# Kernel tuning notes

Hardware: AMD Instinct MI355X
Metric: run time of the kernel (lower is better)

## Reference

```python
"""One layer of a hybrid diffusion / flow-matching backbone, run for two request groups with shared weights.

Trunk layer (pre-RMSNorm, adaLN modulation, plain residual adds):
  h = RMSNorm(x) * (1 + scale1) + shift1
  x = x + gate1 * W_o( sigmoid(za) * GQA_attn(h) + sigmoid(zr) * HGRN2_bidir(h) )
  h = RMSNorm(x) * (1 + scale2) + shift2
  x = x + gate2 * ConvFFN(h)
with one combined input projection feeding both token mixers and both merge gates.
Context tokens are modulated by c_ctx and read only context; latent tokens are modulated by c,
attend in one softmax to all latent keys (2-D axial rotary) plus all cached context keys, and
start each HGRN2 direction scan from that direction's final context state.

Inputs:
  x_prompt   (BATCH, SEQ, D_MODEL)            context tokens of new requests
  x_sample   (DEC_BATCH, DEC_SEQ, D_MODEL)    noisy latent tokens (grid width GRID_W)
  c          (DEC_BATCH, D_MODEL)             conditioning vector of the denoising requests
  cache_k    (DEC_BATCH, DEPTH, PAST_LEN, N_KV_HEADS, HEAD_DIM)  normalised context keys
  cache_v    (DEC_BATCH, DEPTH, PAST_LEN, N_KV_HEADS, HEAD_DIM)  context values
  state_hgrn (DEC_BATCH, DEPTH, 2, R_HEADS, R_DK, R_DV)          final context HGRN2 state [fwd, bwd]
  c_ctx (D_MODEL,) and the layer weights.
Outputs (tuple):
  y_prompt       (BATCH, SEQ, D_MODEL)
  y_sample       (DEC_BATCH, DEC_SEQ, D_MODEL)
  new_cache_k    (BATCH, DEPTH, SEQ, N_KV_HEADS, HEAD_DIM)
  new_cache_v    (BATCH, DEPTH, SEQ, N_KV_HEADS, HEAD_DIM)
  new_state_hgrn (BATCH, DEPTH, 2, R_HEADS, R_DK, R_DV)
"""
import jax, jax.numpy as jnp
from jax import lax
import numpy as np

D_MODEL = 1024
BATCH = 16
SEQ = 256
DEPTH = 1
DEC_BATCH = 8
DEC_SEQ = 2048
PAST_LEN = 512

GRID_W = 64
HEAD_DIM = 64
N_HEADS = D_MODEL // HEAD_DIM
N_KV_HEADS = N_HEADS // 4
KV_GROUP = N_HEADS // N_KV_HEADS
ROPE_THETA = 10000.0
Q_BLOCK = 128
R_DK = 128
R_HEADS = D_MODEL // R_DK
R_DV = D_MODEL // R_HEADS
CHUNK = 64
D_FF = 2816
EPS = 1e-6
ATT_W = N_HEADS * HEAD_DIM
KV_W = N_KV_HEADS * HEAD_DIM
REC_K = R_HEADS * R_DK
REC_V = R_HEADS * R_DV
IN_WIDTHS = (ATT_W, KV_W, KV_W, REC_K, REC_K, REC_K, REC_V, REC_V, D_MODEL, D_MODEL)
IN_W = sum(IN_WIDTHS)
IN_SPLITS = tuple(int(s) for s in np.cumsum(IN_WIDTHS)[:-1])


def rmsnorm(x, gain):
    xf = x.astype(jnp.float32)
    y = xf * lax.rsqrt(jnp.mean(xf * xf, axis=-1, keepdims=True) + EPS)
    return (y * gain.astype(jnp.float32)).astype(x.dtype)


def axial_angles(n_tokens):
    rows = n_tokens // GRID_W
    row = jnp.repeat(jnp.arange(rows, dtype=jnp.float32), GRID_W)
    col = jnp.tile(jnp.arange(GRID_W, dtype=jnp.float32), rows)
    half = HEAD_DIM // 2
    inv_freq = 1.0 / (ROPE_THETA ** (jnp.arange(0, half, 2, dtype=jnp.float32) / half))
    return row[:, None] * inv_freq, col[:, None] * inv_freq


def _rotate(xa, ang):
    x1, x2 = jnp.split(xa, 2, axis=-1)
    cos = jnp.cos(ang)[None, :, None, :]
    sin = jnp.sin(ang)[None, :, None, :]
    return jnp.concatenate([x1 * cos - x2 * sin, x1 * sin + x2 * cos], axis=-1)


def apply_axial_rope(x, ang_row, ang_col):
    xf = x.astype(jnp.float32)
    half = HEAD_DIM // 2
    return jnp.concatenate([_rotate(xf[..., :half], ang_row), _rotate(xf[..., half:], ang_col)], axis=-1).astype(x.dtype)


def block_attention(q, k, v):
    B, Lq = q.shape[0], q.shape[1]
    nb = Lq // Q_BLOCK
    qb = q.reshape(B, nb, Q_BLOCK, N_KV_HEADS, KV_GROUP, HEAD_DIM).transpose(1, 0, 2, 3, 4, 5)
    kf = k.astype(jnp.float32)
    vf = v.astype(jnp.float32)
    scale = HEAD_DIM ** -0.5

    def one_block(qblk):
        s = jnp.einsum("bqkgd,bskd->bkgqs", qblk.astype(jnp.float32), kf) * scale
        p = jax.nn.softmax(s, axis=-1)
        return jnp.einsum("bkgqs,bskd->bqkgd", p, vf)

    o = lax.map(one_block, qb)
    return o.transpose(1, 0, 2, 3, 4, 5).reshape(B, Lq, ATT_W).astype(q.dtype)


def chunk_recurrence(q, k, v, g, s0):
    B, L, H, _ = q.shape
    DV = v.shape[-1]
    nc = L // CHUNK

    def to_chunks(a):
        return a.reshape(B, nc, CHUNK, H, a.shape[-1]).transpose(1, 0, 3, 2, 4)

    causal = jnp.tril(jnp.ones((CHUNK, CHUNK), jnp.float32))

    def step(S, inp):
        qc, kc, vc, gc = inp
        b = jnp.cumsum(gc, axis=2)
        b_last = b[:, :, -1:, :]
        q_dec = qc * jnp.exp(b)
        k_dec = kc * jnp.exp(-b)
        scores = jnp.einsum("bhtk,bhsk->bhts", q_dec, k_dec) * causal
        o = jnp.einsum("bhts,bhsv->bhtv", scores, vc) + jnp.einsum("bhtk,bhkv->bhtv", q_dec, S)
        S_new = jnp.exp(b_last[:, :, 0, :])[..., None] * S + jnp.einsum("bhsk,bhsv->bhkv", kc * jnp.exp(b_last - b), vc)
        return S_new, o

    S_fin, o = lax.scan(step, s0.astype(jnp.float32), (to_chunks(q), to_chunks(k), to_chunks(v), to_chunks(g)))
    return o.transpose(1, 0, 3, 2, 4).reshape(B, L, H, DV), S_fin


def token_mixer(h, w_in, w_o, q_gain, k_gain, r_gain, lb, ang_row, ang_col, ctx_k, ctx_v, s0_fwd, s0_bwd):
    B, L, _ = h.shape
    f32 = jnp.float32
    aq, ak, av, rq, rf_fwd, rf_bwd, ri, rg, za, zr = jnp.split(h @ w_in, IN_SPLITS, axis=-1)
    q = rmsnorm(aq.reshape(B, L, N_HEADS, HEAD_DIM), q_gain)
    k = rmsnorm(ak.reshape(B, L, N_KV_HEADS, HEAD_DIM), k_gain)
    v = av.reshape(B, L, N_KV_HEADS, HEAD_DIM)
    if ctx_k is None:
        k_all, v_all = k, v
    else:
        q = apply_axial_rope(q, ang_row, ang_col)
        k = apply_axial_rope(k, ang_row, ang_col)
        k_all = jnp.concatenate([k, ctx_k.astype(k.dtype)], axis=1)
        v_all = jnp.concatenate([v, ctx_v.astype(v.dtype)], axis=1)
    attn = block_attention(q, k_all, v_all)
    rqf = jax.nn.silu(rq.astype(f32)).reshape(B, L, R_HEADS, R_DK) * (R_DK ** -0.5)
    rif = ri.astype(f32).reshape(B, L, R_HEADS, R_DV)

    def gates(zf, lb_d):
        f = lb_d + (1.0 - lb_d) * jax.nn.sigmoid(zf.astype(f32).reshape(B, L, R_HEADS, R_DK))
        return 1.0 - f, jnp.log(f)

    k_f, g_f = gates(rf_fwd, lb[0])
    k_b, g_b = gates(rf_bwd, lb[1])
    if s0_fwd is None:
        s0_fwd = jnp.zeros((B, R_HEADS, R_DK, R_DV), f32)
        s0_bwd = jnp.zeros((B, R_HEADS, R_DK, R_DV), f32)
    o_f, S_f = chunk_recurrence(rqf, k_f, rif, g_f, s0_fwd)
    o_b, S_b = chunk_recurrence(rqf[:, ::-1], k_b[:, ::-1], rif[:, ::-1], g_b[:, ::-1], s0_bwd)
    o_rec = rmsnorm(o_f + o_b[:, ::-1], r_gain) * jax.nn.silu(rg.astype(f32)).reshape(B, L, R_HEADS, R_DV)
    rec = o_rec.reshape(B, L, REC_V).astype(h.dtype)
    merged = jax.nn.sigmoid(za) * attn + jax.nn.sigmoid(zr) * rec
    return merged @ w_o, k, v, S_f, S_b


def conv_ffn(h, w_up, conv_w, conv_b, w_down):
    u = h @ w_up
    up = jnp.pad(u, ((0, 0), (1, 1), (0, 0)))
    u = up[:, :-2] * conv_w[0] + up[:, 1:-1] * conv_w[1] + up[:, 2:] * conv_w[2] + conv_b
    a, b = jnp.split(u, 2, axis=-1)
    return (jax.nn.silu(a) * b) @ w_down


def adaln(cond, w, b):
    mod = (jax.nn.silu(cond) @ w + b).reshape(cond.shape[0], 6, D_MODEL)
    return tuple(mod[:, i][:, None, :] for i in range(6))


def setup_inputs(seed: int = 0) -> dict:
    key = jax.random.key(seed)
    ks = jax.random.split(key, 24)
    d = D_MODEL

    def nrm(k, shape, s):
        return jax.random.normal(k, shape, jnp.float32) * s

    return {
        "x_prompt": nrm(ks[0], (BATCH, SEQ, d), 1.0),
        "x_sample": nrm(ks[1], (DEC_BATCH, DEC_SEQ, d), 1.0),
        "c": nrm(ks[2], (DEC_BATCH, d), 1.0),
        "cache_k": nrm(ks[3], (DEC_BATCH, DEPTH, PAST_LEN, N_KV_HEADS, HEAD_DIM), 1.0),
        "cache_v": nrm(ks[4], (DEC_BATCH, DEPTH, PAST_LEN, N_KV_HEADS, HEAD_DIM), 1.0),
        "state_hgrn": nrm(ks[5], (DEC_BATCH, DEPTH, 2, R_HEADS, R_DK, R_DV), 0.5),
        "c_ctx": nrm(ks[6], (d,), 1.0),
        "ada_w": nrm(ks[7], (DEPTH, d, 6 * d), 0.5 * d ** -0.5),
        "ada_b": nrm(ks[8], (DEPTH, 6 * d), 0.02),
        "norm1": 1.0 + nrm(ks[9], (DEPTH, d), 0.02),
        "norm2": 1.0 + nrm(ks[10], (DEPTH, d), 0.02),
        "w_in": nrm(ks[11], (DEPTH, d, IN_W), d ** -0.5),
        "q_norm": 1.0 + nrm(ks[12], (DEPTH, HEAD_DIM), 0.02),
        "k_norm": 1.0 + nrm(ks[13], (DEPTH, HEAD_DIM), 0.02),
        "hgrn_lb_logits": nrm(ks[14], (2, DEPTH + 1, REC_K), 0.1),
        "hgrn_norm": 1.0 + nrm(ks[15], (DEPTH, R_DV), 0.02),
        "w_o": nrm(ks[16], (DEPTH, d, d), d ** -0.5),
        "w_up": nrm(ks[17], (DEPTH, d, 2 * D_FF), d ** -0.5),
        "conv_w": nrm(ks[18], (DEPTH, 3, 2 * D_FF), 3 ** -0.5),
        "conv_b": nrm(ks[19], (DEPTH, 2 * D_FF), 0.02),
        "w_down": nrm(ks[20], (DEPTH, D_FF, d), D_FF ** -0.5),
        "final_norm": 1.0 + nrm(ks[21], (d,), 0.02),
    }


def reference(x_prompt, x_sample, c, cache_k, cache_v, state_hgrn, c_ctx, ada_w, ada_b, norm1, norm2,
              w_in, q_norm, k_norm, hgrn_lb_logits, hgrn_norm, w_o, w_up, conv_w, conv_b, w_down, final_norm):
    lb_all = jnp.cumsum(jax.nn.softmax(hgrn_lb_logits.astype(jnp.float32), axis=1), axis=1)
    ang_row, ang_col = axial_angles(x_sample.shape[1])
    xp, xs = x_prompt, x_sample
    new_k, new_v, new_s = [], [], []
    for l in range(DEPTH):
        lb = lb_all[:, l].reshape(2, R_HEADS, R_DK)
        sh1, sc1, g1, sh2, sc2, g2 = adaln(c_ctx[None, :], ada_w[l], ada_b[l])
        h = rmsnorm(xp, norm1[l]) * (1.0 + sc1) + sh1
        out, k_c, v_c, s_f, s_b = token_mixer(h, w_in[l], w_o[l], q_norm[l], k_norm[l], hgrn_norm[l], lb,
                                              None, None, None, None, None, None)
        xp = xp + g1 * out
        h = rmsnorm(xp, norm2[l]) * (1.0 + sc2) + sh2
        xp = xp + g2 * conv_ffn(h, w_up[l], conv_w[l], conv_b[l], w_down[l])
        new_k.append(k_c)
        new_v.append(v_c)
        new_s.append(jnp.stack([s_f, s_b], axis=1).astype(xp.dtype))
        sh1, sc1, g1, sh2, sc2, g2 = adaln(c, ada_w[l], ada_b[l])
        h = rmsnorm(xs, norm1[l]) * (1.0 + sc1) + sh1
        out, _, _, _, _ = token_mixer(h, w_in[l], w_o[l], q_norm[l], k_norm[l], hgrn_norm[l], lb,
                                      ang_row, ang_col, cache_k[:, l], cache_v[:, l],
                                      state_hgrn[:, l, 0], state_hgrn[:, l, 1])
        xs = xs + g1 * out
        h = rmsnorm(xs, norm2[l]) * (1.0 + sc2) + sh2
        xs = xs + g2 * conv_ffn(h, w_up[l], conv_w[l], conv_b[l], w_down[l])
    y_prompt = rmsnorm(xp, final_norm)
    y_sample = rmsnorm(xs, final_norm)
    new_cache_k = jnp.stack(new_k, axis=1)
    new_cache_v = jnp.stack(new_v, axis=1)
    new_state_hgrn = jnp.stack(new_s, axis=1)
    return (y_prompt, y_sample, new_cache_k, new_cache_v, new_state_hgrn)
```

## Files before the change

### kernel.hip

```cpp
#include <hip/hip_runtime.h>
#include <hip/hip_cooperative_groups.h>
#include <hip/hip_bf16.h>
#include <cstdio>
#include <cstdint>
#include <cmath>
namespace cg = cooperative_groups;

constexpr int DM = 1024, NPR = 4096  , MTOT = 20480, MH = 10240  ;
constexpr int INW = 8704, DFF = 2816, UPW = 5632;
constexpr int KVP = 256;
constexpr float EPS = 1e-6f;
constexpr float QSCALE = 0.125f * 1.4426950408889634f;

#define GAS __attribute__((address_space(1)))
#define LAS __attribute__((address_space(3)))
typedef unsigned short bf16_t;
typedef float f32x2 __attribute__((ext_vector_type(2)));
typedef unsigned u32x2 __attribute__((ext_vector_type(2)));
typedef float f32x16 __attribute__((ext_vector_type(16)));

__device__ __forceinline__ float bf2f(unsigned short h) { return __uint_as_float(((unsigned)h) << 16); }
__device__ __forceinline__ float bflo(unsigned w) { return __uint_as_float(w << 16); }
__device__ __forceinline__ float bfhi(unsigned w) { return __uint_as_float(w & 0xffff0000u); }
__device__ __forceinline__ float fsigmoid(float x) { return __builtin_amdgcn_rcpf(1.0f + __expf(-x)); }
// ... 132 lines not shown
#pragma unroll
                            for (int j = 0; j < 4; ++j) { const float l = lb[j]; g[j] = __logf(l + (1.0f - l) * fsigmoid(v[j])); }
                            u32x2 w; w.x = pkh2(g[0], g[1]); w.y = pkh2(g[2], g[3]); *(u32x2*)(rp + 32 * bj + 16 * n) = w; }
                    EPI_FENCE(); }
        } else if (T < 26) {
            const bool sig = T >= 22; bf16_t* base = (sig ? ZA : RI) + ((T - 18) & 3) * 256 + wc * 64;
#pragma unroll
            for (int ai = 0; ai < 2; ++ai)
#pragma unroll
                for (int m = 0; m < 4; ++m) { bf16_t* rp = base + (unsigned)((lrow0 + ai * HALF + m * 16) * DM + 4 * fq);
#pragma unroll
                    for (int bj = 0; bj < 2; ++bj)
#pragma unroll
                        for (int n = 0; n < 2; ++n) { f32x4 v = acc[ai][bj][m][n];
                            if (sig) {
#pragma unroll
                                for (int j = 0; j < 4; ++j) v[j] = fsigmoid(v[j]); }
                            *(u32x2*)(rp + 32 * bj + 16 * n) = pk4(v); }
                    EPI_FENCE(); }
        } else {
            bf16_t* base = PP + (T - 26) * 128 + wc * 32;
#pragma unroll
            for (int ai = 0; ai < 2; ++ai)
#pragma unroll
                for (int m = 0; m < 4; ++m) { bf16_t* rp = base + (unsigned)((lrow0 + ai * HALF + m * 16) * DM + 4 * fq);
#pragma unroll
                    for (int n = 0; n < 2; ++n) { const f32x4 a = acc[ai][0][m][n], b = acc[ai][1][m][n]; f32x4 o;
#pragma unroll
                        for (int j = 0; j < 4; ++j) o[j] = fsilu(a[j]) * fsigmoid(b[j]);
                        *(u32x2*)(rp + 16 * n) = pk4(o); }
                    EPI_FENCE(); }
        }
    }
};

struct EpiResid {
    static constexpr bool PERM = false, AFTER_DRAIN = false;
    const float* basep; const float* bases; float* out; const float* modb; int goff; int hf;
    __device__ __forceinline__ void operator()(const f32x4 (&acc)[2][2][4][2], const Unit& u, int wr, int wc, int fr, int fq) const {
        const int grow0 = hf * MH + u.pm * BM; const int mi = mod_of_row(grow0);
        const int col0 = u.pn * BM + wc * 64 + 4 * fq;
        const float* base = grow0 < NPR ? basep + (size_t)grow0 * DM : bases + (size_t)(grow0 - NPR) * DM;
        float* ob = out + (size_t)grow0 * DM;
        const float* gp = modb + mi * 6144 + goff + col0;
#pragma unroll
        for (int ai = 0; ai < 2; ++ai)
#pragma unroll
            for (int m = 0; m < 4; ++m) { const unsigned off = (unsigned)((ai * HALF + wr * 64 + m * 16 + fr) * DM + col0);
#pragma unroll
                for (int bj = 0; bj < 2; ++bj)
#pragma unroll
                    for (int n = 0; n < 2; ++n) { const f32x4 b = *(const f32x4*)(base + off + 32 * bj + 16 * n); const f32x4 gt = *(const f32x4*)(gp + 32 * bj + 16 * n);
                        *(f32x4*)(ob + off + 32 * bj + 16 * n) = b + gt * acc[ai][bj][m][n]; }
                EPI_FENCE(); }
    }
};

struct EpiPlain {
    static constexpr bool PERM = false, AFTER_DRAIN = false;
    bf16_t* O; int ldc;
    __device__ __forceinline__ void operator()(const f32x4 (&acc)[2][2][4][2], const Unit& u, int wr, int wc, int fr, int fq) const {
        bf16_t* base = O + u.pn * BM + wc * 64 + 4 * fq;
#pragma unroll
        for (int ai = 0; ai < 2; ++ai)
#pragma unroll
            for (int m = 0; m < 4; ++m) { bf16_t* rp = base + (size_t)(u.pm * BM + ai * HALF + wr * 64 + m * 16 + fr) * ldc;
#pragma unroll
                for (int bj = 0; bj < 2; ++bj)
#pragma unroll
                    for (int n = 0; n < 2; ++n) *(u32x2*)(rp + 32 * bj + 16 * n) = pk4(acc[ai][bj][m][n]); }
    }
};

template <class Epi, class Sched, bool ALIGN_EPI = false, bool SP2 = false>
__device__ __forceinline__ void gemm_phase(PG8_LAS unsigned char* lds, const Gemm g, const Sched& S, const Epi& E) {
    int tid_o = threadIdx.x; asm volatile("" : "+v"(tid_o));
    const int tid = tid_o, wid = __builtin_amdgcn_readfirstlane(tid >> 6), lane = tid & 63, wr = wid >> 2, wc = wid & 3, fr = lane & 15, fq = lane >> 4;
    const int K = g.K, nt = K / BK;
    unsigned voffA[2], voffB[2];
#pragma unroll
    for (int i = 0; i < 2; ++i) { int R, C; stage_rc(tid * 16 + i * 8192, R, C); const int Rb = Epi::PERM ? ((R & ~31) + perm32(R & 31)) : R;
        voffA[i] = (unsigned)(R * K + C) * 2u; voffB[i] = (unsigned)(Rb * K + C) * 2u; }
    const size_t kstep = (size_t)(BK * 2);
    const size_t hstep = (size_t)HALF * K * 2;
    const size_t tstep = 2 * hstep;
    const unsigned ldsw = (unsigned)wid * 1024u;
    const int aoff = lds_byte(wr * 64 + fr, fq * 8), boff = lds_byte(wc * 32 + fr, fq * 8);
#define PG8_SA(b, h) (((b) * 2 + (h)) * HTB)
#define PG8_SB(b, h) ((4 + (b) * 2 + (h)) * HTB)
#define PG8_STAGE(bufoff, gbase, voff) do { _Pragma("unroll") for (int _i = 0; _i < 2; ++_i) \
        __builtin_amdgcn_global_load_lds((const unsigned*)((const char*)(gbase) + (voff)[_i]), (PG8_LAS unsigned*)(lds + (bufoff) + ldsw + _i * 8192), 16, 0, 0); } while (0)
#define PG8_LDA(dst, b, h) do { _Pragma("unroll") for (int m = 0; m < 4; ++m) _Pragma("unroll") for (int k = 0; k < 2; ++k) dst[m][k] = *(const PG8_LAS bf16x8*)(lds + PG8_SA(b, h) + aoff + m * 2048 + k * 1024); } while (0)
#define PG8_LDB(dst, b, h) do { _Pragma("unroll") for (int n = 0; n < 2; ++n) _Pragma("unroll") for (int k = 0; k < 2; ++k) dst[n][k] = *(const PG8_LAS bf16x8*)(lds + PG8_SB(b, h) + boff + n * 2048 + k * 1024); } while (0)
#define PG8_MMA(ai, bj, At, Bt) do { __builtin_amdgcn_s_setprio(1); _Pragma("unroll") for (int m = 0; m < 4; ++m) _Pragma("unroll") for (int n = 0; n < 2; ++n) _Pragma("unroll") for (int k = 0; k < 2; ++k) \
        acc[ai][bj][m][n] = __builtin_amdgcn_mfma_f32_16x16x32_bf16(Bt[n][k], At[m][k], acc[ai][bj][m][n], 0, 0, 0); __builtin_amdgcn_s_setprio(0); } while (0)
#define PG8_WAIT_V(n) asm volatile("s_waitcnt vmcnt(" #n ")" ::: "memory")
#define PG8_WAIT_L(n) asm volatile("s_waitcnt lgkmcnt(" #n ")" ::: "memory")
#define PG8_BAR __builtin_amdgcn_s_barrier()
#define PG8_SCHED __builtin_amdgcn_sched_barrier(0)
    Unit cur, nxt; int ui = 0;
    if (!S.next(0, cur)) return;
    f32x4 acc[2][2][4][2];
#pragma unroll
    for (int a = 0; a < 2; ++a)
#pragma unroll
        for (int b = 0; b < 2; ++b)
// ... 254 lines not shown
  #define ENDW(tt) do{ if((tt)+3<NT){WAIT_BAR(2);} else if((tt)+2<NT){WAIT_BAR(1);} else {WAIT_BAR(0);} }while(0)
  for(;t+1<NT;t+=2){
    STEP(pB0,pB1,pA0,pA1,t,(t+3<NT),(t+1<NT),(t+1<NT));       ENDW(t);   RESC(); ROT();
    STEP(pA0,pA1,pB0,pB1,t+1,(t+4<NT),(t+2<NT),(t+2<NT));     ENDW(t+1); RESC(); ROT();
  }
  STEP(pB0,pB1,pA0,pA1,NT-1,false,false,false); RESC();
  { float sacc=pB0[0]+pB0[1]; _Pragma("unroll") for(int r=2;r<16;++r)sacc+=pB0[r]; _Pragma("unroll") for(int r=0;r<16;++r)sacc+=pB1[r]; l_reg+=sacc;
    pw0=(u32x4){PKW(pB0,0),PKW(pB0,2),PKW(pB0,4),PKW(pB0,6)};pw1=(u32x4){PKW(pB0,8),PKW(pB0,10),PKW(pB0,12),PKW(pB0,14)};pw2=(u32x4){PKW(pB1,0),PKW(pB1,2),PKW(pB1,4),PKW(pB1,6)};pw3=(u32x4){PKW(pB1,8),PKW(pB1,10),PKW(pB1,12),PKW(pB1,14)};
    SBAR(); pv(o,vb0+sl_cur,PAF(0),PAF(1),PAF(2),PAF(3)); }
  #undef PKW
  #undef PAF
  #undef VFR
  #undef PIN
  #undef MX3
  #undef GAPA
  #undef GAPB
  #undef EX
  #undef VRD
  #undef KRD
  #undef STEP
  #undef ENDW
  {auto rr=__builtin_amdgcn_permlane32_swap(__float_as_uint(l_reg),__float_as_uint(l_reg),false,false);l_reg=__uint_as_float(rr[0])+__uint_as_float(rr[1]);}
  if(hi==0)wsf[32+r32]=l_reg;asm volatile("s_waitcnt lgkmcnt(0)":::"memory");
  float rli[16];
  #pragma unroll
  for(int r=0;r<16;++r)rli[r]=__builtin_amdgcn_rcpf(wsf[32+crow(r,hi)]);
  bf16*Ow=Ou+(long)(wid*QBLK)*DM;
  { bf16*stg=(bf16*)(shm+LDS_OST)+wid*2048;
    #pragma unroll
    for(int r=0;r<16;++r){const int orow=crow(r,hi);
      #pragma unroll
      for(int d0=0;d0<2;++d0)stg[orow*64+d0*32+r32]=__float2bfloat16(o[d0][r]*rli[r]);}
    asm volatile("s_waitcnt lgkmcnt(0)":::"memory");
    #pragma unroll
    for(int i=0;i<4;++i){const int row=i*8+(lane>>3),ch=lane&7; const u32x4 v=*(const u32x4*)(stg+row*64+ch*8); if(wr_)ATTN_STORE16(Ow+(long)row*DM+ch*8,v);} }
  asm volatile("s_waitcnt lgkmcnt(0)\n\ts_barrier":::"memory");
  #undef DMA_K
  #undef DMA_V
  #undef CMASK
  #undef START
  #undef RESC
  #undef ROT
}
constexpr int ATTN_LDS_BYTES=LDS_BYTES;
#undef SBAR
#undef WAIT_BAR
}

#ifndef MK_SINGLE
#define MK_SINGLE 1
#endif
constexpr int NWAVES = 8, NTHR = 512;
constexpr size_t MiB = 1u << 20;
constexpr size_t WS_CTL = 0, WS_BAR = 8192, WS_MOD = 32768, CTL_ZERO_BYTES = 32768 + 9 * 6144 * 4, WS_ROPE = 512 * 1024, WS_LBT = 528 * 1024, WS_MODB = 768 * 1024;
constexpr size_t WS_WIN = 2 * MiB, WS_WO = 19 * MiB, WS_WUP = 21 * MiB, WS_WDN = 32 * MiB;
constexpr size_t WS_H = 38 * MiB, WS_Q = 58 * MiB, WS_ZA = 78 * MiB, WS_RQ = 98 * MiB, WS_GF = 118 * MiB, WS_GB = 138 * MiB, WS_RI = 158 * MiB, WS_PP = 178 * MiB, WS_K = 198 * MiB, WS_V = 205 * MiB;
constexpr size_t WS_U = 58 * MiB, WS_ACT = 168 * MiB, WS_END = 223 * MiB;
constexpr int RING_BYTES = 131072, LDS_BYTES = 147456;
constexpr int N_PHASES = 21;

typedef unsigned v4u __attribute__((ext_vector_type(4)));
#define LDS_WAIT() asm volatile("s_waitcnt lgkmcnt(0)" ::: "memory")
__device__ __forceinline__ unsigned f2bf(float f) { unsigned u = __builtin_bit_cast(unsigned, f); return (u + 0x7fffu + ((u >> 16) & 1u)) >> 16; }
__device__ __forceinline__ unsigned pk2(float lo, float hi) { return pg8::cvt_pk_bf16(lo, hi); }

#define RLX_AGENT __ATOMIC_RELAXED, __HIP_MEMORY_SCOPE_AGENT
#define XB_TMO      128
#define XB_XCNT(j)  (256  + 64 * (j))
#define XB_XSUB(j)  (1280 + 64 * (j))
#define XB_XGEN(j)  (2304 + 64 * (j))
#define XB_TOP      3328
#define XB_TOPGEN   3392
#define XCD_BAR_WORDS 3456
#define XB_SPIN_CAP (1u << 18)

__device__ __forceinline__ unsigned xb_ld(unsigned* p)              { return __hip_atomic_load(p, __ATOMIC_RELAXED, __HIP_MEMORY_SCOPE_AGENT); }
__device__ __forceinline__ unsigned xb_add(unsigned* p, unsigned v) { return __hip_atomic_fetch_add(p, v, __ATOMIC_RELAXED, __HIP_MEMORY_SCOPE_AGENT); }
__device__ __forceinline__ unsigned xb_xcc_id() { return (unsigned)__builtin_amdgcn_s_getreg((3 << 11) | 20) & 0xFu; }
#define XB_SPIN(cond, bar) do { unsigned _sp = 0; while (cond) { __builtin_amdgcn_s_sleep(1); \
    if ((++_sp & 255u) == 0u) { if (xb_ld(&(bar)[XB_TMO])) break; if (_sp > XB_SPIN_CAP) { atomicAdd(&(bar)[XB_TMO], 1u); break; } } } } while (0)

struct XcdBarrier {
    unsigned* bar; unsigned x;
    volatile LAS unsigned* st;
};

__device__ __forceinline__ XcdBarrier xcd_barrier_post(unsigned* bar, volatile LAS unsigned* st) {
    XcdBarrier b; b.bar = bar; b.x = xb_xcc_id(); b.st = st;
    if (threadIdx.x == 0) (void)xb_add(&bar[XB_XCNT(b.x)], 1u);
    return b;
}
__device__ __forceinline__ void xcd_barrier_complete(unsigned* bar, unsigned x, unsigned& nloc, unsigned& nx) {
    const unsigned G = gridDim.x * gridDim.y * gridDim.z;
    unsigned sum, cnt, mine, sp = 0u;
    for (;;) {
        sum = 0u; cnt = 0u; mine = 0u;
#pragma unroll
        for (unsigned j = 0; j < 16; ++j) { const unsigned c = xb_ld(&bar[XB_XCNT(j)]); sum += c; cnt += (c > 0u) ? 1u : 0u; mine = (j == x) ? c : mine; }
        if (sum == G) break;
        __builtin_amdgcn_s_sleep(1);
        if ((++sp & 255u) == 0u) { if (xb_ld(&bar[XB_TMO])) break; if (sp > XB_SPIN_CAP) { atomicAdd(&bar[XB_TMO], 1u); break; } }
    }
    nloc = mine > 0u ? mine : 1u; nx = cnt > 0u ? cnt : 1u;
}

__device__ __forceinline__ void xcd_barrier(const XcdBarrier& b) {
    asm volatile("s_waitcnt vmcnt(0)" ::: "memory");
    __syncthreads();
    if (threadIdx.x == 0) {
        unsigned* bar = b.bar;
// ... 196 lines not shown
#pragma unroll
            for (int x = 0; x < 2; ++x)
#pragma unroll
                for (int r = 0; r < 16; ++r) S[x][r] *= dec[r];
#pragma unroll
            for (int ks = 0; ks < 4; ++ks) {
                const pg8::bf16x8 af = *(const LAS pg8::bf16x8*)(lds + R_K2T + (kb * 32 + r32) * 144 + (16 * ks + 8 * hi) * 2);
#pragma unroll
                for (int x = 0; x < 2; ++x) {
                    const pg8::bf16x8 bf = *(const LAS pg8::bf16x8*)(lds + R_VT + ((dvt0 + x) * 32 + r32) * 144 + (16 * ks + 8 * hi) * 2);
                    S[x] = __builtin_amdgcn_mfma_f32_32x32x16_bf16(af, bf, S[x], 0, 0, 0);
                }
            }
        }
        __syncthreads();
        REC_WRITE_ST();
    }
    if (sfin && wr_) {
#pragma unroll
        for (int x = 0; x < 2; ++x)
#pragma unroll
            for (int r = 0; r < 16; ++r) sfin[(size_t)(kb * 32 + crow(r, hi)) * 128 + (dvt0 + x) * 32 + r32] = S[x][r];
    }
#undef REC_WRITE_ST
#undef REC_ROW
#undef REC_LOAD
}

__global__ void __launch_bounds__(NTHR, 2) fwd_mega(Args args) {
    extern __shared__ __attribute__((aligned(16))) unsigned char lds_raw[];
    LAS unsigned char* lds = (LAS unsigned char*)lds_raw;
    const int G = gridDim.x, bx = blockIdx.x, NGW = G * NWAVES;
typedef const __attribute__((address_space(4))) Args* KArgs;
#define PH_IDS() int tid = threadIdx.x; asm volatile("" : "+v"(tid)); const int lane = tid & 63, wave = __builtin_amdgcn_readfirstlane(tid >> 6), gw = bx * NWAVES + wave; (void)lane; (void)gw; \
    KArgs ap = (KArgs)__builtin_amdgcn_kernarg_segment_ptr(); asm volatile("" : "+s"(ap)); unsigned char* const ws = ap->ws; float* const dout = ap->out; (void)ws; (void)dout;
#define AIN(i) (ap->in[i])
#define WSB(off) ((bf16_t*)(ws + (off)))
#define WSF(off) ((float*)(ws + (off)))
    const int lo = args.ph_lo, hi_ph = args.ph_hi;
    volatile LAS unsigned* bst = (volatile LAS unsigned*)(lds + RING_BYTES + 64);
    if (threadIdx.x < 2) bst[threadIdx.x] = 0u;
    __syncthreads();
    XcdBarrier xbar = xcd_barrier_post((unsigned*)(args.ws + WS_BAR), bst);
    cg::grid_group grid = cg::this_grid();
#ifndef PHMASK
#define PHMASK 0xFFFF
#endif
#define PEN(j) (((PHMASK) >> (j)) & 1)
#ifndef DUPMASK
#define DUPMASK 0
#endif
#define DUP(j) (((DUPMASK) >> (j)) & 1)
#define IN(k) (lo <= (k) && (k) < hi_ph)
#define SEAM(k) do { if (IN(k) && IN((k) + 1)) { if ((k) == 0) grid.sync(); else xcd_barrier(xbar); } } while (0)

    if (PEN(10) && IN(0)) { PH_IDS(); p0_prep(ap, lds, gw, NGW, wave, lane); if (DUP(10)) p0_prep(ap, lds, gw, NGW, wave, lane, true); SEAM(0); }

    for (int hf = 0; hf < 2; ++hf) {
        const int pb = 1 + hf * 10;
        if (PEN(0) && IN(pb + 0)) { PH_IDS(); for (int rep_ = 0; rep_ <= DUP(0); ++rep_) {
            const float* xp = AIN(0); const float* xs = AIN(1); const float* adab = AIN(8); const float* mod = WSF(WS_MOD); bf16_t* H = WSB(WS_H); bf16_t* Kb = WSB(WS_K); bf16_t* Vb = WSB(WS_V);
            for (int r = gw; r < MH; r += NGW) { const int grow = hf * MH + r; const float* src = grow < NPR ? xp + (size_t)grow * DM : xs + (size_t)(grow - NPR) * DM;
                norm_row<0>(src, AIN(9), mod + mod_of_row(grow) * 6144, adab, 0, 1024, H + (size_t)r * DM, nullptr, lane); }
            if (hf == 0) { float* modb = WSF(WS_MODB); for (int i = gw * 64 + lane; i < 9 * 6144; i += NGW * 64) modb[i] = mod[i] + adab[i % 6144]; }
            const int nb = hf ? 5 : 3, b0 = hf ? 3 : 0;
            for (int r = gw; r < 2 * nb * 512; r += NGW) { const int kv = r / (nb * 512), rr = r % (nb * 512), b = rr >> 9, p = rr & 511;
                const float* src = (kv ? AIN(4) : AIN(3)) + ((size_t)(b0 + b) * 512 + p) * KVP + 4 * lane;
                bf16_t* dst = (kv ? Vb : Kb) + (size_t)((hf ? b * 2560 : NPR + b * 2560) + 2048 + p) * KVP + 4 * lane;
                const pg8::f32x4 v = *(const pg8::f32x4*)src; u32x2 wv; wv.x = pk2(v[0], v[1]); wv.y = pk2(v[2], v[3]); *(u32x2*)dst = wv; }
            }
            SEAM(pb + 0);
        }
        if (PEN(1) && IN(pb + 1)) { PH_IDS(); for (int rep_ = 0; rep_ <= DUP(1); ++rep_) {
            pg8::Gemm g{WSB(WS_H), WSB(WS_WIN), MH, INW, DM}; pg8::StaticOrder S; S.init(MH, INW, G, bx);
            float* nck = dout + (size_t)MTOT * DM; float* ncv = nck + (size_t)NPR * KVP;
            pg8::EpiInProj E{WSB(WS_Q), WSB(WS_K), WSB(WS_V), WSB(WS_RQ), WSB(WS_GF), WSB(WS_GB), WSB(WS_RI), WSB(WS_ZA), WSB(WS_PP), nck, ncv, AIN(12), AIN(13), WSF(WS_LBT), WSF(WS_ROPE), hf};
            pg8::gemm_phase<pg8::EpiInProj, pg8::StaticOrder, true, true>(lds, g, S, E);
            }
            SEAM(pb + 1);
        }
        if (PEN(2) && IN(pb + 2)) { PH_IDS(); for (int rep_ = 0; rep_ <= DUP(2); ++rep_) {
            const int nlong = hf ? 80 : 48, nbig = hf ? 640 : 384, nshort = hf ? 0 : 256, nsmall = hf ? 0 : 256;
#ifndef DUPREC
#define DUPREC 0
#endif
#ifndef DUPATT
#define DUPATT 0
#endif
            const int ndl = DUPREC ? nlong : 0, nda = DUPATT ? nbig : 0;
            const int ntot = ndl + nda + nlong + nbig + nshort + nsmall;
            LAS int* slot = (LAS int*)(lds + RING_BYTES); unsigned* ctl = (unsigned*)(ws + WS_CTL);
            bf16_t* Qb = WSB(WS_Q); bf16_t* Kb = WSB(WS_K); bf16_t* Vb = WSB(WS_V); bf16_t* RQ = WSB(WS_RQ); bf16_t* GF = WSB(WS_GF); bf16_t* GB = WSB(WS_GB); bf16_t* RI = WSB(WS_RI);
            float* nst = dout + (size_t)MTOT * DM + 2 * (size_t)NPR * KVP;
            for (;;) {
                __syncthreads();
                if (tid == 0) *slot = (int)atomicAdd(ctl + 64 * hf, 1u);
                __syncthreads();
                int it = *slot;
                if (it >= ntot) break;
                bool wr = true;
                if (it < ndl) wr = false; else { it -= ndl; if (it < nda) { wr = false; it += nlong; } else it -= nda; }
                if (it < nlong) {
                    const int b = it >> 4, rh = (it >> 1) & 7, dir = it & 1; const int bglob = hf ? 3 + b : b;
                    rec_scan(lds, RQ, dir ? GB : GF, RI, (hf ? 0 : NPR) + b * 2048, 2048, rh, dir, AIN(5) + (size_t)((bglob * 2 + dir) * 8 + rh) * 16384, nullptr, wr);
                } else if ((it -= nlong) < nbig) {
                    const int gq = it & 3, qb = (it >> 2) & 7, kvh = (it >> 5) & 3, b = it >> 7, h = kvh * 4 + gq;
                    const int lrow0 = (hf ? 0 : NPR) + b * 2048 + qb * 256, kvr0 = (hf ? 0 : NPR) + b * 2560;
                    attn_body::attn_unit<8>((const attn_body::bf16*)(Qb + (size_t)lrow0 * DM + h * 64), (const attn_body::bf16*)(Kb + (size_t)kvr0 * KVP + kvh * 64), (const attn_body::bf16*)(Vb + (size_t)kvr0 * KVP + kvh * 64),
                                            (attn_body::bf16*)(Qb + (size_t)lrow0 * DM + h * 64), 40, (char*)lds_raw, wr);
                } else if ((it -= nbig) < nshort) {
                    const int seq = it >> 4, rh = (it >> 1) & 7, dir = it & 1;
                    rec_scan(lds, RQ, dir ? GB : GF, RI, seq * 256, 256, rh, dir, nullptr, nst + (size_t)((seq * 2 + dir) * 8 + rh) * 16384);
                } else {
                    it -= nshort; const int seq = it >> 4, h = it & 15, kvh = h >> 2;
                    attn_body::attn_unit<8>((const attn_body::bf16*)(Qb + (size_t)(seq * 256) * DM + h * 64), (const attn_body::bf16*)(Kb + (size_t)(seq * 256) * KVP + kvh * 64), (const attn_body::bf16*)(Vb + (size_t)(seq * 256) * KVP + kvh * 64),
                                            (attn_body::bf16*)(Qb + (size_t)(seq * 256) * DM + h * 64), 4, (char*)lds_raw);
                }
            }
            }
            SEAM(pb + 2);
        }
        if (PEN(3) && IN(pb + 3)) { PH_IDS(); for (int rep_ = 0; rep_ <= DUP(3); ++rep_) {
            const float* hg = AIN(15); bf16_t* Qb = WSB(WS_Q); bf16_t* ZA = WSB(WS_ZA); bf16_t* GF = WSB(WS_GF); bf16_t* GB = WSB(WS_GB); bf16_t* PP = WSB(WS_PP); bf16_t* H = WSB(WS_H);
            for (int r = gw; r < MH; r += NGW) {
                const size_t off = (size_t)r * DM + 16 * lane;
                v4u o[2], z[2], f[2], bq[2], p[2];
#pragma unroll
                for (int e = 0; e < 2; ++e) { o[e] = *(const v4u*)(Qb + off + 8 * e); z[e] = *(const v4u*)(ZA + off + 8 * e); f[e] = *(const v4u*)(GF + off + 8 * e); bq[e] = *(const v4u*)(GB + off + 8 * e); p[e] = *(const v4u*)(PP + off + 8 * e); }
                float s[16]; float ss = 0.f;
#pragma unroll
                for (int e = 0; e < 2; ++e)
#pragma unroll
                    for (int q = 0; q < 4; ++q) { s[8 * e + 2 * q] = bflo(f[e][q]) + bflo(bq[e][q]); s[8 * e + 2 * q + 1] = bfhi(f[e][q]) + bfhi(bq[e][q]); }
#pragma unroll
                for (int q = 0; q < 16; ++q) ss += s[q] * s[q];
                ss += __shfl_xor(ss, 1); ss += __shfl_xor(ss, 2); ss += __shfl_xor(ss, 4);
                const float rs = __builtin_amdgcn_rsqf(ss * (1.0f / 128.0f) + EPS);
                const int gc = (16 * lane) & 127;
                v4u outw[2];
#pragma unroll
                for (int e = 0; e < 2; ++e)
#pragma unroll
                    for (int q = 0; q < 4; ++q) {
                        const int i0 = 8 * e + 2 * q;
                        const float m0 = bflo(o[e][q]) * bflo(z[e][q]) + bflo(p[e][q]) * (s[i0] * rs * hg[gc + i0]);
                        const float m1 = bfhi(o[e][q]) * bfhi(z[e][q]) + bfhi(p[e][q]) * (s[i0 + 1] * rs * hg[gc + i0 + 1]);
                        outw[e][q] = pk2(m0, m1);
                    }
                *(v4u*)(H + off) = outw[0]; *(v4u*)(H + off + 8) = outw[1];
            }
            }
            SEAM(pb + 3);
        }
        if (PEN(4) && IN(pb + 4)) { PH_IDS(); for (int rep_ = 0; rep_ <= DUP(4); ++rep_) {
            pg8::Gemm g{WSB(WS_H), WSB(WS_WO), MH, DM, DM}; pg8::StaticOrder S; S.init(MH, DM, G, bx);
            pg8::EpiResid E{AIN(0), AIN(1), dout, WSF(WS_MODB), 2048, hf};
            pg8::gemm_phase<pg8::EpiResid, pg8::StaticOrder, true, true>(lds, g, S, E);
            }
            SEAM(pb + 4);
        }
        if (PEN(5) && IN(pb + 5)) { PH_IDS(); for (int rep_ = 0; rep_ <= DUP(5); ++rep_) {
            for (int r = gw; r < MH; r += NGW) { const int grow = hf * MH + r;
                norm_row<0>(dout + (size_t)grow * DM, AIN(10), WSF(WS_MOD) + mod_of_row(grow) * 6144, AIN(8), 3072, 4096, WSB(WS_H) + (size_t)r * DM, nullptr, lane); }
            }
            SEAM(pb + 5);
        }
        if (PEN(6) && IN(pb + 6)) { PH_IDS(); for (int rep_ = 0; rep_ <= DUP(6); ++rep_) {
            pg8::Gemm g{WSB(WS_H), WSB(WS_WUP), MH, UPW, DM}; pg8::StaticOrder S; S.init(MH, UPW, G, bx);
            pg8::EpiPlain E{WSB(WS_U), UPW};
            pg8::gemm_phase<pg8::EpiPlain, pg8::StaticOrder, true, true>(lds, g, S, E);
            }
            SEAM(pb + 6);
        }
        if (PEN(7) && IN(pb + 7)) { PH_IDS(); for (int rep_ = 0; rep_ <= DUP(7); ++rep_) {
            const float* cw = AIN(18); const float* cb = AIN(19); const bf16_t* U = WSB(WS_U); bf16_t* ACT = WSB(WS_ACT);
            for (int r = gw; r < MH; r += NGW) {
                const int grow = hf * MH + r; const int t = grow < NPR ? (grow & 255) : ((grow - NPR) & 2047); const int Ls = grow < NPR ? 256 : 2048;
                const bool hp = t > 0, hn = t < Ls - 1;
                const bf16_t* ur = U + (size_t)r * UPW;
                for (int st = 0; st < 11; ++st) {
                    const int c = (st * 64 + lane) * 4;
                    float res[2][4];
#pragma unroll
                    for (int ab = 0; ab < 2; ++ab) {
                        const int cc = c + ab * DFF;
                        const u32x2 u1 = *(const u32x2*)(ur + cc);
                        u32x2 u0 = {0u, 0u}, u2 = {0u, 0u};
                        if (hp) u0 = *(const u32x2*)(ur - UPW + cc);
                        if (hn) u2 = *(const u32x2*)(ur + UPW + cc);
                        const pg8::f32x4 w0 = *(const pg8::f32x4*)(cw + cc), w1 = *(const pg8::f32x4*)(cw + UPW + cc), w2 = *(const pg8::f32x4*)(cw + 2 * UPW + cc), bb = *(const pg8::f32x4*)(cb + cc);
                        res[ab][0] = w0[0] * bflo(u0.x) + w1[0] * bflo(u1.x) + w2[0] * bflo(u2.x) + bb[0];
                        res[ab][1] = w0[1] * bfhi(u0.x) + w1[1] * bfhi(u1.x) + w2[1] * bfhi(u2.x) + bb[1];
                        res[ab][2] = w0[2] * bflo(u0.y) + w1[2] * bflo(u1.y) + w2[2] * bflo(u2.y) + bb[2];
                        res[ab][3] = w0[3] * bfhi(u0.y) + w1[3] * bfhi(u1.y) + w2[3] * bfhi(u2.y) + bb[3];
                    }
                    u32x2 wv; wv.x = pk2(fsilu(res[0][0]) * res[1][0], fsilu(res[0][1]) * res[1][1]); wv.y = pk2(fsilu(res[0][2]) * res[1][2], fsilu(res[0][3]) * res[1][3]);
                    *(u32x2*)(ACT + (size_t)r * DFF + c) = wv;
                }
            }
            }
            SEAM(pb + 7);
        }
        if (PEN(8) && IN(pb + 8)) { PH_IDS(); for (int rep_ = 0; rep_ <= DUP(8); ++rep_) {
            pg8::Gemm g{WSB(WS_ACT), WSB(WS_WDN), MH, DM, DFF}; pg8::StaticOrder S; S.init(MH, DM, G, bx);
            pg8::EpiResid E{dout, dout + (size_t)NPR * DM, dout, WSF(WS_MODB), 5120, hf};
            pg8::gemm_phase<pg8::EpiResid, pg8::StaticOrder, true, true>(lds, g, S, E);
            }
            SEAM(pb + 8);
        }
        if (PEN(9) && IN(pb + 9)) { PH_IDS(); for (int rep_ = 0; rep_ <= DUP(9); ++rep_) {
            for (int r = gw; r < MH; r += NGW) { const int grow = hf * MH + r; float* row = dout + (size_t)grow * DM;
                norm_row<1>(row, AIN(21), nullptr, nullptr, 0, 0, nullptr, row, lane); }
            }
            SEAM(pb + 9);
        }
    }
#undef IN
#undef SEAM
}

extern "C" void kernel_launch(void* const* d_in, const int* in_sizes, int n_in, void* d_out, int out_size, void* d_ws, size_t ws_size, hipStream_t stream) {
    static int grid = 0;
    if (grid == 0) {
        if (n_in != 22 || ws_size < WS_END) { fprintf(stderr, "kernel_launch: unexpected n_in %d / ws_size %zu\n", n_in, ws_size); grid = -1; return; }
        int dev = 0, cus = 0, per_cu = 0;
        hipGetDevice(&dev); hipDeviceGetAttribute(&cus, hipDeviceAttributeMultiprocessorCount, dev);
        if (hipFuncSetAttribute((const void*)fwd_mega, hipFuncAttributeMaxDynamicSharedMemorySize, LDS_BYTES) != hipSuccess) { fprintf(stderr, "kernel_launch: hipFuncSetAttribute failed\n"); grid = -1; return; }
        if (hipOccupancyMaxActiveBlocksPerMultiprocessor(&per_cu, (const void*)fwd_mega, NTHR, LDS_BYTES) != hipSuccess || per_cu < 1) { fprintf(stderr, "kernel_launch: occupancy query says %d\n", per_cu); per_cu = 1; }
        (void)hipGetLastError();
        grid = cus;
    }
    if (grid < 0) return;
    hipMemsetAsync((char*)d_ws + WS_CTL, 0, CTL_ZERO_BYTES, stream);
    Args a{};
    for (int i = 0; i < 22; ++i) a.in[i] = (const float*)d_in[i];
    a.out = (float*)d_out; a.ws = (unsigned char*)d_ws;
#if MK_SINGLE
    a.ph_lo = 0; a.ph_hi = N_PHASES;
    void* kargs[] = {&a};
    hipError_t e = hipLaunchCooperativeKernel((const void*)fwd_mega, dim3(grid), dim3(NTHR), kargs, LDS_BYTES, stream);
    if (e != hipSuccess) fprintf(stderr, "kernel_launch: cooperative launch failed: %s (grid %d)\n", hipGetErrorString(e), grid);
#else
    for (int p = 0; p < N_PHASES; ++p) { a.ph_lo = p; a.ph_hi = p + 1; hipLaunchKernelGGL(fwd_mega, dim3(grid), dim3(NTHR), LDS_BYTES, stream, a); }
#endif
}
```

Before: 1.713 ms.

## Fold second RMSNorm into W_o epilogue and up-projection epilogue

Removes the standalone norm2 phase. The W_o residual epilogue now writes x*gamma in bf16 and atomically accumulates per-row sums of squares. The up-projection epilogue applies the per-row rstd and adds a precomputed shift@W_up bias vector. The conv/SiLU phase is also restructured to slide a 16-row window so neighbouring rows are reused. The SEAM macro changes too, which alters barrier behaviour. The costs are atomics, a bf16 rounding of unnormalised x*gamma, and a prep matvec over W_up.

New measurement: 1.647 ms. 3.8% less time.

```diff
diff --git a/kernel.hip b/kernel.hip
--- a/kernel.hip
+++ b/kernel.hip
@@ -208,6 +208,51 @@
 #pragma unroll
                     for (int n = 0; n < 2; ++n) { const f32x4 b = *(const f32x4*)(base + off + 32 * bj + 16 * n); const f32x4 gt = *(const f32x4*)(gp + 32 * bj + 16 * n);
                         *(f32x4*)(ob + off + 32 * bj + 16 * n) = b + gt * acc[ai][bj][m][n]; }
+                EPI_FENCE(); }
+    }
+};
+
+struct EpiResidW {
+    static constexpr bool PERM = false, AFTER_DRAIN = false;
+    const float* basep; const float* bases; float* out; const float* modb; const float* gam; bf16_t* Hn; float* rowss; int goff; int hf;
+    __device__ __forceinline__ void operator()(const f32x4 (&acc)[2][2][4][2], const Unit& u, int wr, int wc, int fr, int fq) const {
+        const int grow0 = hf * MH + u.pm * BM; const int mi = mod_of_row(grow0);
+        const int col0 = u.pn * BM + wc * 64 + 4 * fq;
+        const float* base = grow0 < NPR ? basep + (size_t)grow0 * DM : bases + (size_t)(grow0 - NPR) * DM;
+        float* ob = out + (size_t)grow0 * DM; bf16_t* hb = Hn + (size_t)(u.pm * BM) * DM; float* rs = rowss + grow0;
+        const float* gp = modb + mi * 6144 + goff + col0; const float* gm = gam + mi * 1024 + col0;
+#pragma unroll
+        for (int ai = 0; ai < 2; ++ai)
+#pragma unroll
+            for (int m = 0; m < 4; ++m) { const int r = ai * HALF + wr * 64 + m * 16 + fr; const unsigned off = (unsigned)(r * DM + col0); float ss = 0.f;
+#pragma unroll
+                for (int bj = 0; bj < 2; ++bj)
+#pragma unroll
+                    for (int n = 0; n < 2; ++n) { const f32x4 b = *(const f32x4*)(base + off + 32 * bj + 16 * n); const f32x4 gt = *(const f32x4*)(gp + 32 * bj + 16 * n); const f32x4 gg = *(const f32x4*)(gm + 32 * bj + 16 * n);
+                        const f32x4 x1 = b + gt * acc[ai][bj][m][n];
+                        *(f32x4*)(ob + off + 32 * bj + 16 * n) = x1; *(u32x2*)(hb + off + 32 * bj + 16 * n) = pk4(x1 * gg);
+                        ss += (x1[0] * x1[0] + x1[1] * x1[1]) + (x1[2] * x1[2] + x1[3] * x1[3]); }
+                ss += __shfl_xor(ss, 16); ss += __shfl_xor(ss, 32);
+                if (fq == 0) atomicAdd(rs + r, ss);
+                EPI_FENCE(); }
+    }
+};
+
+struct EpiUp {
+    static constexpr bool PERM = false, AFTER_DRAIN = false;
+    bf16_t* O; int ldc; const float* rowss; const float* shw; int hf;
+    __device__ __forceinline__ void operator()(const f32x4 (&acc)[2][2][4][2], const Unit& u, int wr, int wc, int fr, int fq) const {
+        const int grow0 = hf * MH + u.pm * BM; const int mi = mod_of_row(grow0);
+        bf16_t* base = O + (size_t)(u.pm * BM) * ldc + u.pn * BM + wc * 64; const float* sp = shw + mi * UPW + u.pn * BM + wc * 64 + 4 * fq; const float* rs = rowss + grow0;
+#pragma unroll
+        for (int ai = 0; ai < 2; ++ai)
+#pragma unroll
+            for (int m = 0; m < 4; ++m) { const int r = ai * HALF + wr * 64 + m * 16 + fr; bf16_t* rp = base + (unsigned)(r * ldc + 4 * fq);
+                const float rstd = __builtin_amdgcn_rsqf(rs[r] * (1.0f / 1024.0f) + EPS);
+#pragma unroll
+                for (int bj = 0; bj < 2; ++bj)
+#pragma unroll
+                    for (int n = 0; n < 2; ++n) *(u32x2*)(rp + 32 * bj + 16 * n) = pk4(acc[ai][bj][m][n] * rstd + *(const f32x4*)(sp + 32 * bj + 16 * n));
                 EPI_FENCE(); }
     }
 };
@@ -568,10 +613,10 @@
 #endif
 constexpr int NWAVES = 8, NTHR = 512;
 constexpr size_t MiB = 1u << 20;
-constexpr size_t WS_CTL = 0, WS_BAR = 8192, WS_MOD = 32768, CTL_ZERO_BYTES = 32768 + 9 * 6144 * 4, WS_ROPE = 512 * 1024, WS_LBT = 528 * 1024, WS_MODB = 768 * 1024;
+constexpr size_t WS_CTL = 0, WS_BAR = 8192, WS_MOD = 32768, WS_ROWSS = 262144, CTL_ZERO_BYTES = 262144 + 20480 * 4, WS_SHW = 1024 * 1024, WS_GAM = 1280 * 1024, WS_ROPE = 512 * 1024, WS_LBT = 528 * 1024, WS_MODB = 768 * 1024;
 constexpr size_t WS_WIN = 2 * MiB, WS_WO = 19 * MiB, WS_WUP = 21 * MiB, WS_WDN = 32 * MiB;
 constexpr size_t WS_H = 38 * MiB, WS_Q = 58 * MiB, WS_ZA = 78 * MiB, WS_RQ = 98 * MiB, WS_GF = 118 * MiB, WS_GB = 138 * MiB, WS_RI = 158 * MiB, WS_PP = 178 * MiB, WS_K = 198 * MiB, WS_V = 205 * MiB;
-constexpr size_t WS_U = 58 * MiB, WS_ACT = 168 * MiB, WS_END = 223 * MiB;
+constexpr size_t WS_U = 58 * MiB, WS_ACT = 168 * MiB, WS_H2 = 223 * MiB, WS_END = 243 * MiB;
 constexpr int RING_BYTES = 131072, LDS_BYTES = 147456;
 constexpr int N_PHASES = 21;
 
@@ -874,7 +919,7 @@
 #endif
 #define DUP(j) (((DUPMASK) >> (j)) & 1)
 #define IN(k) (lo <= (k) && (k) < hi_ph)
-#define SEAM(k) do { if (IN(k) && IN((k) + 1)) { if ((k) == 0) grid.sync(); else xcd_barrier(xbar); } } while (0)
+#define SEAM(k) do { if (IN(k) && IN((k) + 1)) { if (lo < 0) grid.sync();     xcd_barrier(xbar); } } while (0)
 
     if (PEN(10) && IN(0)) { PH_IDS(); p0_prep(ap, lds, gw, NGW, wave, lane); if (DUP(10)) p0_prep(ap, lds, gw, NGW, wave, lane, true); SEAM(0); }
 
@@ -884,7 +929,23 @@
             const float* xp = AIN(0); const float* xs = AIN(1); const float* adab = AIN(8); const float* mod = WSF(WS_MOD); bf16_t* H = WSB(WS_H); bf16_t* Kb = WSB(WS_K); bf16_t* Vb = WSB(WS_V);
             for (int r = gw; r < MH; r += NGW) { const int grow = hf * MH + r; const float* src = grow < NPR ? xp + (size_t)grow * DM : xs + (size_t)(grow - NPR) * DM;
                 norm_row<0>(src, AIN(9), mod + mod_of_row(grow) * 6144, adab, 0, 1024, H + (size_t)r * DM, nullptr, lane); }
-            if (hf == 0) { float* modb = WSF(WS_MODB); for (int i = gw * 64 + lane; i < 9 * 6144; i += NGW * 64) modb[i] = mod[i] + adab[i % 6144]; }
+            if (hf == 0) { float* modb = WSF(WS_MODB); for (int i = gw * 64 + lane; i < 9 * 6144; i += NGW * 64) modb[i] = mod[i] + adab[i % 6144];
+                float* gam = WSF(WS_GAM); const float* n2 = AIN(10); for (int i = gw * 64 + lane; i < 9 * 1024; i += NGW * 64) { const int b = i >> 10, cc = i & 1023; gam[i] = n2[cc] * (1.0f + mod[b * 6144 + 4096 + cc] + adab[4096 + cc]); }
+                float* shw = WSF(WS_SHW); const bf16_t* WUP = WSB(WS_WUP);
+                for (int p = gw; p < UPW; p += NGW) {
+                    const v4u w0 = *(const v4u*)(WUP + (size_t)p * DM + 16 * lane), w1 = *(const v4u*)(WUP + (size_t)p * DM + 16 * lane + 8);
+                    float wv[16];
+#pragma unroll
+                    for (int q = 0; q < 4; ++q) { wv[2 * q] = bflo(w0[q]); wv[2 * q + 1] = bfhi(w0[q]); wv[8 + 2 * q] = bflo(w1[q]); wv[8 + 2 * q + 1] = bfhi(w1[q]); }
+                    const int T = p >> 8, pl = p & 255, lc = T * 256 + ((pl >> 5) & 3) * 64 + (pl >> 7) * 32 + (pl & 31);
+#pragma unroll 1
+                    for (int b = 0; b < 9; ++b) { float s = 0.f;
+#pragma unroll
+                        for (int q = 0; q < 4; ++q) { const pg8::f32x4 a = *(const pg8::f32x4*)(mod + b * 6144 + 3072 + 16 * lane + 4 * q) + *(const pg8::f32x4*)(adab + 3072 + 16 * lane + 4 * q);
+                            s += a[0] * wv[4 * q] + a[1] * wv[4 * q + 1] + a[2] * wv[4 * q + 2] + a[3] * wv[4 * q + 3]; }
+                        s = wave_sum(s); if (lane == 0) shw[b * UPW + lc] = s; }
+                }
+            }
             const int nb = hf ? 5 : 3, b0 = hf ? 3 : 0;
             for (int r = gw; r < 2 * nb * 512; r += NGW) { const int kv = r / (nb * 512), rr = r % (nb * 512), b = rr >> 9, p = rr & 511;
                 const float* src = (kv ? AIN(4) : AIN(3)) + ((size_t)(b0 + b) * 512 + p) * KVP + 4 * lane;
@@ -976,48 +1037,42 @@
         }
         if (PEN(4) && IN(pb + 4)) { PH_IDS(); for (int rep_ = 0; rep_ <= DUP(4); ++rep_) {
             pg8::Gemm g{WSB(WS_H), WSB(WS_WO), MH, DM, DM}; pg8::StaticOrder S; S.init(MH, DM, G, bx);
-            pg8::EpiResid E{AIN(0), AIN(1), dout, WSF(WS_MODB), 2048, hf};
-            pg8::gemm_phase<pg8::EpiResid, pg8::StaticOrder, true, true>(lds, g, S, E);
+            pg8::EpiResidW E{AIN(0), AIN(1), dout, WSF(WS_MODB), WSF(WS_GAM), WSB(WS_H2), WSF(WS_ROWSS), 2048, hf};
+            pg8::gemm_phase<pg8::EpiResidW, pg8::StaticOrder, true, true>(lds, g, S, E);
             }
             SEAM(pb + 4);
         }
-        if (PEN(5) && IN(pb + 5)) { PH_IDS(); for (int rep_ = 0; rep_ <= DUP(5); ++rep_) {
-            for (int r = gw; r < MH; r += NGW) { const int grow = hf * MH + r;
-                norm_row<0>(dout + (size_t)grow * DM, AIN(10), WSF(WS_MOD) + mod_of_row(grow) * 6144, AIN(8), 3072, 4096, WSB(WS_H) + (size_t)r * DM, nullptr, lane); }
-            }
-            SEAM(pb + 5);
-        }
         if (PEN(6) && IN(pb + 6)) { PH_IDS(); for (int rep_ = 0; rep_ <= DUP(6); ++rep_) {
-            pg8::Gemm g{WSB(WS_H), WSB(WS_WUP), MH, UPW, DM}; pg8::StaticOrder S; S.init(MH, UPW, G, bx);
-            pg8::EpiPlain E{WSB(WS_U), UPW};
-            pg8::gemm_phase<pg8::EpiPlain, pg8::StaticOrder, true, true>(lds, g, S, E);
+            pg8::Gemm g{WSB(WS_H2), WSB(WS_WUP), MH, UPW, DM}; pg8::StaticOrder S; S.init(MH, UPW, G, bx);
+            pg8::EpiUp E{WSB(WS_U), UPW, WSF(WS_ROWSS), WSF(WS_SHW), hf};
+            pg8::gemm_phase<pg8::EpiUp, pg8::StaticOrder, true, true>(lds, g, S, E);
             }
             SEAM(pb + 6);
         }
         if (PEN(7) && IN(pb + 7)) { PH_IDS(); for (int rep_ = 0; rep_ <= DUP(7); ++rep_) {
             const float* cw = AIN(18); const float* cb = AIN(19); const bf16_t* U = WSB(WS_U); bf16_t* ACT = WSB(WS_ACT);
-            for (int r = gw; r < MH; r += NGW) {
-                const int grow = hf * MH + r; const int t = grow < NPR ? (grow & 255) : ((grow - NPR) & 2047); const int Ls = grow < NPR ? 256 : 2048;
-                const bool hp = t > 0, hn = t < Ls - 1;
-                const bf16_t* ur = U + (size_t)r * UPW;
-                for (int st = 0; st < 11; ++st) {
-                    const int c = (st * 64 + lane) * 4;
-                    float res[2][4];
-#pragma unroll
-                    for (int ab = 0; ab < 2; ++ab) {
-                        const int cc = c + ab * DFF;
-                        const u32x2 u1 = *(const u32x2*)(ur + cc);
-                        u32x2 u0 = {0u, 0u}, u2 = {0u, 0u};
-                        if (hp) u0 = *(const u32x2*)(ur - UPW + cc);
-                        if (hn) u2 = *(const u32x2*)(ur + UPW + cc);
-                        const pg8::f32x4 w0 = *(const pg8::f32x4*)(cw + cc), w1 = *(const pg8::f32x4*)(cw + UPW + cc), w2 = *(const pg8::f32x4*)(cw + 2 * UPW + cc), bb = *(const pg8::f32x4*)(cb + cc);
-                        res[ab][0] = w0[0] * bflo(u0.x) + w1[0] * bflo(u1.x) + w2[0] * bflo(u2.x) + bb[0];
-                        res[ab][1] = w0[1] * bfhi(u0.x) + w1[1] * bfhi(u1.x) + w2[1] * bfhi(u2.x) + bb[1];
-                        res[ab][2] = w0[2] * bflo(u0.y) + w1[2] * bflo(u1.y) + w2[2] * bflo(u2.y) + bb[2];
-                        res[ab][3] = w0[3] * bfhi(u0.y) + w1[3] * bfhi(u1.y) + w2[3] * bfhi(u2.y) + bb[3];
-                    }
-                    u32x2 wv; wv.x = pk2(fsilu(res[0][0]) * res[1][0], fsilu(res[0][1]) * res[1][1]); wv.y = pk2(fsilu(res[0][2]) * res[1][2], fsilu(res[0][3]) * res[1][3]);
-                    *(u32x2*)(ACT + (size_t)r * DFF + c) = wv;
+            for (int item = gw; item < (MH / 16) * 11; item += NGW) {
+                const int run = item / 11, st = item - run * 11, r0 = run * 16, grow0 = hf * MH + r0;
+                const int t0 = grow0 < NPR ? (grow0 & 255) : ((grow0 - NPR) & 2047); const int Ls = grow0 < NPR ? 256 : 2048;
+                const int c = (st * 64 + lane) * 4;
+                const pg8::f32x4 wa0 = *(const pg8::f32x4*)(cw + c), wa1 = *(const pg8::f32x4*)(cw + UPW + c), wa2 = *(const pg8::f32x4*)(cw + 2 * UPW + c), ba = *(const pg8::f32x4*)(cb + c);
+                const pg8::f32x4 wb0 = *(const pg8::f32x4*)(cw + DFF + c), wb1 = *(const pg8::f32x4*)(cw + UPW + DFF + c), wb2 = *(const pg8::f32x4*)(cw + 2 * UPW + DFF + c), bb = *(const pg8::f32x4*)(cb + DFF + c);
+                const bf16_t* up = U + (size_t)r0 * UPW + c;
+                u32x2 pa = {0u, 0u}, pb2 = {0u, 0u};
+                if (t0 > 0) { pa = *(const u32x2*)(up - UPW); pb2 = *(const u32x2*)(up - UPW + DFF); }
+                u32x2 ca = *(const u32x2*)(up), cb2 = *(const u32x2*)(up + DFF);
+#pragma unroll
+                for (int i = 0; i < 16; ++i) {
+                    u32x2 na = {0u, 0u}, nb = {0u, 0u};
+                    if (t0 + i < Ls - 1) { na = *(const u32x2*)(up + (size_t)(i + 1) * UPW); nb = *(const u32x2*)(up + (size_t)(i + 1) * UPW + DFF); }
+                    pg8::f32x4 a, b;
+                    a[0] = wa0[0] * bflo(pa.x) + wa1[0] * bflo(ca.x) + wa2[0] * bflo(na.x) + ba[0]; a[1] = wa0[1] * bfhi(pa.x) + wa1[1] * bfhi(ca.x) + wa2[1] * bfhi(na.x) + ba[1];
+                    a[2] = wa0[2] * bflo(pa.y) + wa1[2] * bflo(ca.y) + wa2[2] * bflo(na.y) + ba[2]; a[3] = wa0[3] * bfhi(pa.y) + wa1[3] * bfhi(ca.y) + wa2[3] * bfhi(na.y) + ba[3];
+                    b[0] = wb0[0] * bflo(pb2.x) + wb1[0] * bflo(cb2.x) + wb2[0] * bflo(nb.x) + bb[0]; b[1] = wb0[1] * bfhi(pb2.x) + wb1[1] * bfhi(cb2.x) + wb2[1] * bfhi(nb.x) + bb[1];
+                    b[2] = wb0[2] * bflo(pb2.y) + wb1[2] * bflo(cb2.y) + wb2[2] * bflo(nb.y) + bb[2]; b[3] = wb0[3] * bfhi(pb2.y) + wb1[3] * bfhi(cb2.y) + wb2[3] * bfhi(nb.y) + bb[3];
+                    u32x2 wv; wv.x = pk2(fsilu(a[0]) * b[0], fsilu(a[1]) * b[1]); wv.y = pk2(fsilu(a[2]) * b[2], fsilu(a[3]) * b[3]);
+                    *(u32x2*)(ACT + (size_t)(r0 + i) * DFF + c) = wv;
+                    pa = ca; pb2 = cb2; ca = na; cb2 = nb;
                 }
             }
             }
```
